# Kernel optimization log

Measured on AMD Instinct MI355X. Metric: run time of the kernel, lower is better.

The kernel has to match this reference:

```python
"""Two-layer hybrid decoder trunk (causal).

Layer 0 (even): one combined input projection feeds two parallel mixers:
  A: chunked gMLP spatial gating unit (8 channel groups x 128, chunk 128,
     lower-triangular 128x128 position mixing per group),
  B: LongNet-style dilated sliding-window attention (8 heads x 128) with
     (window, dilation) branches (128,1), (512,4), (2048,16); keys gathered by
     stride, ALiBi distance penalty, branches merged by softmax denominators.
  The outputs are concatenated and sent through one output projection.
Layer 1 (odd): stick-breaking attention (16 heads x 128), strictly causal, no
  positional encoding, swept in 128-query blocks.
Every layer: sandwich RMSNorm around the mixer and around a squared-ReLU MLP.

Input  x: (BATCH, SEQ, D_MODEL) float32
Output  : (BATCH, SEQ, D_MODEL)
"""
import jax, jax.numpy as jnp
from jax import lax

D_MODEL = 2048
BATCH = 4
SEQ = 4096
DEPTH = 2

HEAD_DIM = 128
A_WIDTH = D_MODEL // 2
A_GROUPS = A_WIDTH // 128
CHUNK = 128
B_HEADS = (D_MODEL // 2) // HEAD_DIM
B_WIDTH = B_HEADS * HEAD_DIM
DILATED_PAIRS = ((128, 1), (512, 4), (2048, 16))
ATT_BLOCK = 128
C_HEADS = D_MODEL // HEAD_DIM
C_WIDTH = C_HEADS * HEAD_DIM
D_FF = 4 * D_MODEL
N_EVEN = (DEPTH + 1) // 2
N_ODD = DEPTH // 2
RMS_EPS = 1e-6
LN_EPS = 1e-5


def rmsnorm(x, g):
    xf = x.astype(jnp.float32)
    y = xf * lax.rsqrt(jnp.mean(xf * xf, axis=-1, keepdims=True) + RMS_EPS)
    return (y * g.astype(jnp.float32)).astype(x.dtype)


def layernorm(x, g, b):
    xf = x.astype(jnp.float32)
    mu = jnp.mean(xf, axis=-1, keepdims=True)
    var = jnp.mean(jnp.square(xf - mu), axis=-1, keepdims=True)
    y = (xf - mu) * lax.rsqrt(var + LN_EPS)
    return (y * g.astype(jnp.float32) + b.astype(jnp.float32)).astype(x.dtype)


def alibi_slopes(n):
    return jnp.exp2(-8.0 * (jnp.arange(n, dtype=jnp.float32) + 1.0) / n)


def spatial_gating_unit(u, v, ln_g, ln_b, w_s, b_s):
    """u, v: (B, T, A_WIDTH); w_s: (G, CHUNK, CHUNK); b_s: (G, CHUNK)."""
    bsz, t, _ = v.shape
    v = layernorm(v, ln_g, ln_b)
    vg = v.reshape(bsz, t // CHUNK, CHUNK, A_GROUPS, A_WIDTH // A_GROUPS)
    w = jnp.tril(w_s).astype(v.dtype)
    mixed = jnp.einsum('gij,bcjgd->bcigd', w, vg) + b_s.T.astype(v.dtype)[None, None, :, :, None]
    return u * mixed.reshape(bsz, t, A_WIDTH)


def dilated_branch(q, k, v, window, dilation, slopes):
    """Causal dilated sliding window. q (pre-scaled), k, v: (B, T, H, dh).
    Query t attends t - j*dilation, j = 0..window/dilation. Positions are
    regrouped by residue mod dilation (gather by stride); inside each strided
    subsequence this is a banded window of window/dilation previous keys.
    Returns normalised output (B,T,H,dh) float32 and log-denominator (B,T,H)."""
    bsz, t, h, dh = q.shape
    blk = ATT_BLOCK
    win_sub = window // dilation
    period = dilation * blk
    tp = -(-t // period) * period
    pad = tp - t
    sub_len = tp // dilation
    nb = sub_len // blk

    def to_sub(a):
        a = jnp.pad(a, ((0, 0), (0, pad), (0, 0), (0, 0)))
        a = a.reshape(bsz, sub_len, dilation, h, dh).transpose(0, 2, 3, 1, 4)
        return a.reshape(bsz, dilation, h, nb, blk, dh)

    qs, ks, vs = to_sub(q), to_sub(k), to_sub(v)

    def with_prev(a):
        prev = jnp.concatenate([jnp.zeros_like(a[:, :, :, :1]), a[:, :, :, :-1]], axis=3)
        return jnp.concatenate([prev, a], axis=4)

    kw, vw = with_prev(ks), with_prev(vs)
    s = jnp.einsum('brhnqe,brhnke->brhnqk', qs, kw).astype(jnp.float32)

    qi = jnp.arange(blk)[:, None]
    kj = jnp.arange(2 * blk)[None, :]
    dist = qi + blk - kj
    band = (dist >= 0) & (dist <= win_sub)
    first = (jnp.arange(nb) == 0)[:, None, None] & (kj < blk)[None]
    valid = band[None] & ~first
    bias = -slopes[:, None, None] * (dist * dilation).astype(jnp.float32)[None]
    s = s + bias[None, None, :, None]
    s = jnp.where(valid[None, None, None], s, -jnp.inf)
    m = jnp.max(s, axis=-1, keepdims=True)
    p = jnp.exp(s - m)
    den = jnp.sum(p, axis=-1, keepdims=True)
    o = jnp.einsum('brhnqk,brhnke->brhnqe', p, vw.astype(jnp.float32)) / den
    lse = (m + jnp.log(den))[..., 0]

    o = o.reshape(bsz, dilation, h, sub_len, dh).transpose(0, 3, 1, 2, 4).reshape(bsz, tp, h, dh)[:, :t]
    lse = lse.reshape(bsz, dilation, h, sub_len).transpose(0, 3, 1, 2).reshape(bsz, tp, h)[:, :t]
    return o, lse


def dilated_mixture(q, k, v):
    slopes = alibi_slopes(q.shape[2])
    outs, lses = [], []
    for window, dilation in DILATED_PAIRS:
        o, lse = dilated_branch(q, k, v, window, dilation, slopes)
        outs.append(o)
        lses.append(lse)
    wts = jax.nn.softmax(jnp.stack(lses, axis=0), axis=0)
    o = jnp.sum(wts[..., None] * jnp.stack(outs, axis=0), axis=0)
    return o.astype(q.dtype)


def gmlp_dilated_layer(h, w_in, ln_g, ln_b, w_s, b_s, w_out):
    bsz, t, _ = h.shape
    z = h @ w_in
    u, va, q, k, vb = jnp.split(z, [A_WIDTH, 2 * A_WIDTH, 2 * A_WIDTH + B_WIDTH, 2 * A_WIDTH + 2 * B_WIDTH], axis=-1)
    a_out = spatial_gating_unit(jax.nn.gelu(u, approximate=False), jax.nn.gelu(va, approximate=False), ln_g, ln_b, w_s, b_s)
    q = q.reshape(bsz, t, B_HEADS, HEAD_DIM) * (HEAD_DIM ** -0.5)
    k = k.reshape(bsz, t, B_HEADS, HEAD_DIM)
    vb = vb.reshape(bsz, t, B_HEADS, HEAD_DIM)
    b_out = dilated_mixture(q, k, vb).reshape(bsz, t, B_WIDTH)
    return jnp.concatenate([a_out, b_out], axis=-1) @ w_out


def stick_breaking_attention(q, k, v):
    """q (pre-scaled), k, v: (B, H, T, dh). A[t,s] = beta_ts * prod_{s<j<t}(1-beta_tj), s < t."""
    bsz, h, t, dh = q.shape
    nb = t // ATT_BLOCK
    qb = q.reshape(bsz, h, nb, ATT_BLOCK, dh).transpose(2, 0, 1, 3, 4)
    kpos = jnp.arange(t)

    def block(args):
        qblk, start = args
        z = jnp.einsum('bhqe,bhke->bhqk', qblk, k).astype(jnp.float32)
        qpos = start + jnp.arange(ATT_BLOCK)
        causal = kpos[None, :] < qpos[:, None]
        log_1m_beta = jnp.where(causal, jax.nn.log_sigmoid(-z), 0.0)
        rev = lax.cumsum(log_1m_beta, axis=3, reverse=True)
        excl = jnp.concatenate([rev[..., 1:], jnp.zeros_like(rev[..., :1])], axis=-1)
        a = jnp.where(causal, jnp.exp(jax.nn.log_sigmoid(z) + excl), 0.0)
        return jnp.einsum('bhqk,bhke->bhqe', a.astype(v.dtype), v)

    o = lax.map(block, (qb, jnp.arange(nb) * ATT_BLOCK))
    return o.transpose(1, 0, 3, 2, 4).reshape(bsz, t, h * dh)


def stick_breaking_layer(h, w_in, w_out):
    bsz, t, _ = h.shape
    q, k, v = jnp.split(h @ w_in, 3, axis=-1)
    def heads(a):
        return a.reshape(bsz, t, C_HEADS, HEAD_DIM).transpose(0, 2, 1, 3)
    o = stick_breaking_attention(heads(q) * (HEAD_DIM ** -0.5), heads(k), heads(v))
    return o @ w_out


def squared_relu_mlp(h, w1, w2):
    return jnp.square(jax.nn.relu(h @ w1)) @ w2


def setup_inputs(seed: int = 0) -> dict:
    key = jax.random.key(seed)
    ks = jax.random.split(key, 16)
    f32 = jnp.float32
    def nrm(k, shape, scale):
        return jax.random.normal(k, shape, f32) * scale
    def gain(k, shape):
        return 1.0 + 0.02 * jax.random.normal(k, shape, f32)
    return {
        "x": jax.random.normal(ks[0], (BATCH, SEQ, D_MODEL), f32),
        "norm_pre_mix": gain(ks[1], (DEPTH, D_MODEL)),
        "norm_post_mix": gain(ks[2], (DEPTH, D_MODEL)),
        "norm_pre_ffn": gain(ks[3], (DEPTH, D_MODEL)),
        "norm_post_ffn": gain(ks[4], (DEPTH, D_MODEL)),
        "ab_w_in": nrm(ks[5], (N_EVEN, D_MODEL, 2 * A_WIDTH + 3 * B_WIDTH), D_MODEL ** -0.5),
        "sgu_ln_g": gain(ks[6], (N_EVEN, A_WIDTH)),
        "sgu_ln_b": nrm(ks[7], (N_EVEN, A_WIDTH), 0.02),
        "sgu_w": nrm(ks[8], (N_EVEN, A_GROUPS, CHUNK, CHUNK), CHUNK ** -0.5),
        "sgu_b": 1.0 + nrm(ks[9], (N_EVEN, A_GROUPS, CHUNK), 0.1),
        "ab_w_out": nrm(ks[10], (N_EVEN, A_WIDTH + B_WIDTH, D_MODEL), (A_WIDTH + B_WIDTH) ** -0.5),
        "sb_w_in": nrm(ks[11], (N_ODD, D_MODEL, 3 * C_WIDTH), D_MODEL ** -0.5),
        "sb_w_out": nrm(ks[12], (N_ODD, C_WIDTH, D_MODEL), C_WIDTH ** -0.5),
        "ffn_w1": nrm(ks[13], (DEPTH, D_MODEL, D_FF), D_MODEL ** -0.5),
        "ffn_w2": nrm(ks[14], (DEPTH, D_FF, D_MODEL), D_FF ** -0.5),
    }


def reference(x, norm_pre_mix, norm_post_mix, norm_pre_ffn, norm_post_ffn,
              ab_w_in, sgu_ln_g, sgu_ln_b, sgu_w, sgu_b, ab_w_out,
              sb_w_in, sb_w_out, ffn_w1, ffn_w2):
    for layer in range(DEPTH):
        h = rmsnorm(x, norm_pre_mix[layer])
        i = layer // 2
        if layer % 2 == 0:
            y = gmlp_dilated_layer(h, ab_w_in[i], sgu_ln_g[i], sgu_ln_b[i], sgu_w[i], sgu_b[i], ab_w_out[i])
        else:
            y = stick_breaking_layer(h, sb_w_in[i], sb_w_out[i])
        x = x + rmsnorm(y, norm_post_mix[layer])
        h = rmsnorm(x, norm_pre_ffn[layer])
        y = squared_relu_mlp(h, ffn_w1[layer], ffn_w2[layer])
        x = x + rmsnorm(y, norm_post_ffn[layer])
    return x
```

## Files before the change

kernel.hip:

```cpp
#include <hip/hip_runtime.h>
#include <hip/hip_cooperative_groups.h>
#include <cstdio>
#include <cstdint>
#define GAS __attribute__((address_space(1)))
__device__ __forceinline__ int opaque_tid() { int t = (int)threadIdx.x; asm volatile("" : "+v"(t)); return t; }
namespace pg8 {
#define PG8_LAS __attribute__((address_space(3)))
typedef unsigned short bf16_t;
typedef short bf16x8 __attribute__((ext_vector_type(8)));
typedef float f32x4 __attribute__((ext_vector_type(4)));
typedef unsigned u32x4 __attribute__((ext_vector_type(4)));
constexpr int BM = 256, BK = 64, HALF = 128, HTB = HALF * BK * 2  , STAGE_BYTES = 8 * HTB, NXCD = 8, WGM = 4;

__host__ __device__ __forceinline__ int lds_byte(int r, int c) { const int st = (r >> 4) * 2 + (c >> 5), rr = r & 15, cc = c & 31, ob = rr * 64 + cc * 2; return st * 1024 + (ob ^ (((ob >> 9) & 1) << 5)); }
__host__ __device__ __forceinline__ void stage_rc(int b, int& R, int& C) { const int st = b / 1024, sb = b % 1024, swz = sb ^ (((sb >> 9) & 1) << 5); R = (st >> 1) * 16 + swz / 64; C = (st & 1) * 32 + (swz % 64) / 2; }
__host__ __device__ __forceinline__ int perm32(int rho) { const int n = rho >> 4, i = rho & 15; return 8 * (i >> 2) + 4 * n + (i & 3); }

struct Unit { int pm, pn; };
struct Gemm { const GAS bf16_t* A; const GAS bf16_t* Bt; int M, N, K; };

struct StaticOrder {
    int nM, nN, nwg, G, c, wgm, rev;
    __host__ __device__ void init(int M, int N, int G_, int c_, int wgm_ = WGM, int rev_ = 0) { nM = M / BM; nN = N / BM; nwg = nM * nN; G = G_; c = c_; wgm = wgm_; rev = rev_; }
    __host__ __device__ bool next(int i, Unit& u) const {
// ... 209 lines not shown
typedef unsigned u32x4 __attribute__((ext_vector_type(4)));
constexpr int SHM_V = 16384, SHM_K = 16384;
#define KSWZ(row, colB) ((row) * 256 + ((colB) ^ (((row) & 7) << 4)))
#define SBAR() __builtin_amdgcn_sched_barrier(0)
__device__ __forceinline__ int v_st(int k, int c) { const int kk = (k & ~0xC) | ((k & 4) << 1) | ((k & 8) >> 1); return ((kk >> 3) * 4 + (c >> 5)) * 512 + ((kk & 7) * 32 + (c & 31)) * 2; }
__device__ __forceinline__ int v_rd_base(int lane) { return ((lane & 3) << 3) | (((lane >> 2) & 3) << 6) | (((lane >> 4) & 1) << 5) | (((lane >> 5) & 1) << 8); }
__device__ __forceinline__ int crow(int r, int hi) { return (r & 3) + 8 * (r >> 2) + 4 * hi; }
__device__ __forceinline__ unsigned cvtpk(float lo, float hi) { unsigned r; asm volatile("v_cvt_pk_bf16_f32 %0, %1, %2" : "=v"(r) : "v"(lo), "v"(hi)); return r; }

__device__ __forceinline__ void qkt(f32x16& p0, f32x16& p1, const ALAS char* Kb, int r32, int hi, const bf16x8* qr) {
    p0 = f32x16{}; p1 = f32x16{};
    const ALAS char* kb[4];
#pragma unroll
    for (int dd = 0; dd < 4; ++dd) kb[dd] = Kb + KSWZ(r32, (dd * 16 + hi * 8) * 2);
#ifdef ATT_PRIO
    __builtin_amdgcn_s_setprio(1);
#endif
#pragma unroll
    for (int d0 = 0; d0 < 8; ++d0) { const ALAS char* a = kb[d0 & 3] + (d0 >> 2) * 128;
        bf16x8 b0 = *reinterpret_cast<const ALAS bf16x8*>(a);
        bf16x8 b1 = *reinterpret_cast<const ALAS bf16x8*>(a + 32 * 256);
        p0 = __builtin_amdgcn_mfma_f32_32x32x16_bf16(b0, qr[d0], p0, 0, 0, 0);
        p1 = __builtin_amdgcn_mfma_f32_32x32x16_bf16(b1, qr[d0], p1, 0, 0, 0); }
#ifdef ATT_PRIO
    __builtin_amdgcn_s_setprio(0);
#endif
}
__device__ __forceinline__ void pv_tile(f32x16* o, int vb, bf16x8 pa0, bf16x8 pa1, bf16x8 pa2, bf16x8 pa3) {
#define TRRD(dst, off) asm volatile("ds_read_b64_tr_b16 %0, %1 offset:%2" : "=&v"(dst) : "v"(vb), "i"(off) : "memory")
#define PV_D0(d0) do { s16x4 l0, l1, l2, l3, h0, h1, h2, h3; constexpr int b_ = (d0) * 512; \
        TRRD(l0, b_); TRRD(h0, b_ + 2048); TRRD(l1, b_ + 4096); TRRD(h1, b_ + 6144); TRRD(l2, b_ + 8192); TRRD(h2, b_ + 10240); TRRD(l3, b_ + 12288); TRRD(h3, b_ + 14336); \
        asm volatile("s_waitcnt lgkmcnt(0)" ::: "memory"); SBAR(); \
        o[d0] = __builtin_amdgcn_mfma_f32_32x32x16_bf16(pa0, (bf16x8){l0[0], l0[1], l0[2], l0[3], h0[0], h0[1], h0[2], h0[3]}, o[d0], 0, 0, 0); \
        o[d0] = __builtin_amdgcn_mfma_f32_32x32x16_bf16(pa1, (bf16x8){l1[0], l1[1], l1[2], l1[3], h1[0], h1[1], h1[2], h1[3]}, o[d0], 0, 0, 0); \
        o[d0] = __builtin_amdgcn_mfma_f32_32x32x16_bf16(pa2, (bf16x8){l2[0], l2[1], l2[2], l2[3], h2[0], h2[1], h2[2], h2[3]}, o[d0], 0, 0, 0); \
        o[d0] = __builtin_amdgcn_mfma_f32_32x32x16_bf16(pa3, (bf16x8){l3[0], l3[1], l3[2], l3[3], h3[0], h3[1], h3[2], h3[3]}, o[d0], 0, 0, 0); } while (0)
#ifdef ATT_PRIO
    __builtin_amdgcn_s_setprio(1);
#endif
    PV_D0(0); PV_D0(1); PV_D0(2); PV_D0(3);
#ifdef ATT_PRIO
    __builtin_amdgcn_s_setprio(0);
#endif
#undef PV_D0
#undef TRRD
}
__device__ __forceinline__ float swap_sum(float x) { auto rr = __builtin_amdgcn_permlane32_swap(__float_as_uint(x), __float_as_uint(x), false, false); return __uint_as_float(rr[0]) + __uint_as_float(rr[1]); }
__device__ __forceinline__ float swap_max(float x) { auto rr = __builtin_amdgcn_permlane32_swap(__float_as_uint(x), __float_as_uint(x), false, false); return fmaxf(__uint_as_float(rr[0]), __uint_as_float(rr[1])); }
#define PK4(P, B_, OUT) do { unsigned a0 = cvtpk(P[B_+0], P[B_+1]), a1 = cvtpk(P[B_+2], P[B_+3]); \
        unsigned b0 = cvtpk(P[B_+4], P[B_+5]), b1 = cvtpk(P[B_+6], P[B_+7]); \
        auto r0 = __builtin_amdgcn_permlane32_swap(a0, b0, false, false); auto r1 = __builtin_amdgcn_permlane32_swap(a1, b1, false, false); \
        u32x4 w = {r0[0], r1[0], r0[1], r1[1]}; OUT = *reinterpret_cast<bf16x8*>(&w); } while (0)

struct UnitP { const GAS bf16* Q; const GAS bf16* K; const GAS bf16* V; size_t pitch; GAS bf16* O; size_t opitch; GAS float* lse; int lse_stride; int P0; float slope2; };
struct Seam { bf16x8 qr[8]; bf16x8 s0, s1, s2, s3; };
template <int MODE> __device__ __forceinline__ int first_tile(int P0) { if (MODE == 0) { const int lowk = P0 - 128; return lowk > 0 ? lowk / 64 : 0; } else return (P0 + 254) / 64; }
template <int MODE> __device__ __forceinline__ void attn_prefetch(const UnitP& u, Seam& S, int tid) {
    const int wid = __builtin_amdgcn_readfirstlane(tid >> 6), lane = tid & 63, r32 = lane & 31, hi = lane >> 5;
    const int qpos = u.P0 + 32 * wid + r32, sr = tid >> 4, sc = (tid & 15) * 8, kb = first_tile<MODE>(u.P0) * 64;
#pragma unroll
    for (int d0 = 0; d0 < 8; ++d0) S.qr[d0] = *(const GAS bf16x8*)(u.Q + (size_t)qpos * u.pitch + d0 * 16 + hi * 8);
    const GAS bf16* k_ = u.K + (size_t)(kb + sr) * u.pitch + sc; const GAS bf16* v_ = u.V + (size_t)(kb + sr) * u.pitch + sc;
    S.s0 = *(const GAS bf16x8*)k_; S.s1 = *(const GAS bf16x8*)(k_ + 32 * u.pitch); S.s2 = *(const GAS bf16x8*)v_; S.s3 = *(const GAS bf16x8*)(v_ + 32 * u.pitch);
}
template <int MODE>
__device__ __forceinline__ void attn_unit(ALAS char* lds, const UnitP& u, bool has_next, const UnitP& nx, Seam& S) {
    const GAS bf16* Kp = u.K; const GAS bf16* Vp = u.V; const size_t pitch = u.pitch; GAS bf16* Op = u.O; const size_t opitch = u.opitch; GAS float* lsep = u.lse; const int lse_stride = u.lse_stride, P0 = u.P0; const float slope2 = u.slope2;
    const int tid = opaque_tid(), wid = __builtin_amdgcn_readfirstlane(tid >> 6), lane = tid & 63, r32 = lane & 31, hi = lane >> 5;
    const int qlo = P0 + 32 * wid, qpos = qlo + r32;
    ALAS char* V_lds = lds; ALAS char* K_lds = lds + 2 * SHM_V;
    ALAS float* wsf = (ALAS float*)(lds + 2 * SHM_V + 2 * SHM_K) + wid * 64; ALAS float* li_l = wsf; ALAS float* al_l = wsf + 32;
    const int sr = tid >> 4, sc = (tid & 15) * 8, vst0 = v_st(sr, sc), vst1 = v_st(32 + sr, sc), kws = KSWZ(sr, sc * 2);
    const int vb0 = (int)(unsigned)(size_t)V_lds + v_rd_base(lane);
    int NT, tbase, tstep;
    if (MODE == 0) { const int jlo = first_tile<0>(P0); const int jhi = (P0 + 255) / 64; NT = jhi - jlo + 1; tbase = jlo; tstep = 1; }
    else { const int jhi = first_tile<1>(P0); NT = jhi + 1; tbase = jhi; tstep = -1; }
    bf16x8 (&qr)[8] = S.qr;
    bf16x8& sa0 = S.s0; bf16x8& sa1 = S.s1; bf16x8& sa2 = S.s2; bf16x8& sa3 = S.s3;
#define SLOAD(S_, kb_) do { const GAS bf16* k_ = Kp + (size_t)((kb_) + sr) * pitch + sc; const GAS bf16* v_ = Vp + (size_t)((kb_) + sr) * pitch + sc; \
        S_##0 = *(const GAS bf16x8*)k_; S_##1 = *(const GAS bf16x8*)(k_ + 32 * pitch); S_##2 = *(const GAS bf16x8*)v_; S_##3 = *(const GAS bf16x8*)(v_ + 32 * pitch); } while (0)
#define SWRITE(S_, bf_) do { *(ALAS bf16x8*)(K_lds + (bf_) * SHM_K + kws) = S_##0; *(ALAS bf16x8*)(K_lds + (bf_) * SHM_K + kws + 32 * 256) = S_##1; \
        *(ALAS bf16x8*)(V_lds + (bf_) * SHM_V + vst0) = S_##2; *(ALAS bf16x8*)(V_lds + (bf_) * SHM_V + vst1) = S_##3; } while (0)
#define TILE(i_) ((tbase + tstep * (i_)) * 64)
    SWRITE(sa, 0);
    __syncthreads();
    f32x16 o[4] = {};
    float m_reg = -1e30f, l_reg = 0.f, carry = 1.f;
    ALAS int* flg = (ALAS int*)(lds + 2 * SHM_V + 2 * SHM_K + 2048);
    bool alive = true;
    auto step = [&](const int i, const int buf) __attribute__((always_inline)) {
        const int kb = TILE(i);
        alive = (MODE == 0) ? true : (__any(carry != 0.f) != 0);
        const bool act = (MODE == 0) ? (kb <= qlo + 31 && kb + 63 >= qlo - 128) : (kb < qlo + 31 && alive);
        if (act) {
            f32x16 p0, p1; bf16x8 pa0, pa1, pa2, pa3;
            qkt(p0, p1, K_lds + buf * SHM_K, r32, hi, qr);
#if defined(ATT_PROBE) && ATT_PROBE == 1
            asm volatile("" : "+v"(p0), "+v"(p1)); qkt(p0, p1, K_lds + buf * SHM_K, r32, hi, qr);
#endif
            const int dqb = qpos - kb - 4 * hi;
            if (MODE == 0) {
                const float NEG = -__builtin_inff();
#pragma unroll
                for (int r = 0; r < 16; ++r) { const int c = (r & 3) + 8 * (r >> 2); const int d0_ = dqb - c, d1_ = d0_ - 32;
                    p0[r] = ((unsigned)d0_ <= 128u) ? fmaf(-slope2, (float)d0_, p0[r]) : NEG;
                    p1[r] = ((unsigned)d1_ <= 128u) ? fmaf(-slope2, (float)d1_, p1[r]) : NEG; }
                float pmax = p0[0];
#pragma unroll
                for (int r = 1; r < 16; ++r) pmax = fmaxf(pmax, p0[r]);
#pragma unroll
                for (int r = 0; r < 16; ++r) pmax = fmaxf(pmax, p1[r]);
                pmax = swap_max(pmax);
                const float mn = fmaxf(m_reg, pmax), alpha = __builtin_amdgcn_exp2f(m_reg - mn); m_reg = mn;
                float ps = 0.f;
#pragma unroll
                for (int r = 0; r < 16; ++r) { p0[r] = __builtin_amdgcn_exp2f(p0[r] - mn); ps += p0[r]; }
#pragma unroll
                for (int r = 0; r < 16; ++r) { p1[r] = __builtin_amdgcn_exp2f(p1[r] - mn); ps += p1[r]; }
                ps = swap_sum(ps);
                l_reg = l_reg * alpha + ps;
                if (__any(alpha < 1.f)) { if (hi == 0) al_l[r32] = alpha; asm volatile("s_waitcnt lgkmcnt(0)" ::: "memory");
#pragma unroll
                    for (int d_ = 0; d_ < 4; ++d_)
#pragma unroll
                        for (int r = 0; r < 16; ++r) o[d_][r] *= al_l[crow(r, hi)]; }
            } else {
                const bool need_mask = kb + 63 >= qlo;
                f32x16 U0, U1;
#pragma unroll
                for (int r = 0; r < 16; ++r) { U0[r] = __builtin_amdgcn_rcpf(1.f + __builtin_amdgcn_exp2f(p0[r])); U1[r] = __builtin_amdgcn_rcpf(1.f + __builtin_amdgcn_exp2f(p1[r])); }
                if (need_mask) {
#pragma unroll
                    for (int r = 0; r < 16; ++r) { const int c = (r & 3) + 8 * (r >> 2); if (dqb - c <= 0) U0[r] = 1.f; if (dqb - c - 32 <= 0) U1[r] = 1.f; } }
#pragma unroll
                for (int r = 0; r < 16; ++r) { p0[r] = 1.f - U0[r]; p1[r] = 1.f - U1[r]; }
                float T[8], part[8];
#pragma unroll
                for (int G = 0; G < 8; ++G) { const int b = 4 * (G & 3); float g;
                    if (G < 4) { const float t2 = U0[b + 3], t1 = t2 * U0[b + 2], t0 = t1 * U0[b + 1]; g = t0 * U0[b]; U0[b + 2] = t2; U0[b + 1] = t1; U0[b] = t0; }
                    else       { const float t2 = U1[b + 3], t1 = t2 * U1[b + 2], t0 = t1 * U1[b + 1]; g = t0 * U1[b]; U1[b + 2] = t2; U1[b + 1] = t1; U1[b] = t0; }
                    auto rr = __builtin_amdgcn_permlane32_swap(__float_as_uint(g), __float_as_uint(g), false, false);
                    const float glo = __uint_as_float(rr[0]), ghi = __uint_as_float(rr[1]);
                    T[G] = glo * ghi; part[G] = hi ? 1.f : ghi; }
                float run = carry;
#pragma unroll
                for (int G = 7; G >= 0; --G) { const int b = 4 * (G & 3); const float F = run * part[G];
                    if (G < 4) { p0[b + 3] *= F; p0[b + 2] *= F * U0[b + 2]; p0[b + 1] *= F * U0[b + 1]; p0[b] *= F * U0[b]; }
                    else       { p1[b + 3] *= F; p1[b + 2] *= F * U1[b + 2]; p1[b + 1] *= F * U1[b + 1]; p1[b] *= F * U1[b]; }
                    run *= T[G]; }
                carry = run;
            }
            PK4(p0, 0, pa0); PK4(p0, 8, pa1); PK4(p1, 0, pa2); PK4(p1, 8, pa3);
            SBAR();
            pv_tile(o, vb0 + buf * SHM_V, pa0, pa1, pa2, pa3);
#if defined(ATT_PROBE) && ATT_PROBE == 2
            { bf16x8 z = {}; asm volatile("" : "+v"(z)); pv_tile(o, vb0 + buf * SHM_V, z, z, z, z); }
#endif
        }
    };
#if defined(ATT_PROBE) && ATT_PROBE == 3
#define VOTE_X() __syncthreads()
#else
#define VOTE_X()
#endif
#define VOTE(i_) ({ VOTE_X(); bool go_ = true; if (MODE == 1) { if (lane == 0) flg[((i_) & 1) * 8 + wid] = alive ? 1 : 0; __syncthreads(); go_ = __any(flg[((i_) & 1) * 8 + (lane & 7)] != 0) != 0; } else __syncthreads(); go_; })
    for (int i = 0; i < NT; ++i) {
        if (i + 1 < NT) SLOAD(sa, TILE(i + 1));
        step(i, i & 1);
        if (i + 1 < NT) SWRITE(sa, (i & 1) ^ 1);
        if (!VOTE(i)) break;
    }
    if (has_next) attn_prefetch<MODE>(nx, S, tid);
#undef VOTE
#undef TILE
#undef SLOAD
#undef SWRITE
    float rli[16];
    if (MODE == 0) {
        if (hi == 0) { li_l[r32] = l_reg; lsep[(size_t)qpos * lse_stride] = m_reg + __builtin_amdgcn_logf(l_reg); }
        asm volatile("s_waitcnt lgkmcnt(0)" ::: "memory");
#pragma unroll
        for (int r = 0; r < 16; ++r) rli[r] = __builtin_amdgcn_rcpf(li_l[crow(r, hi)]);
    } else {
#pragma unroll
        for (int r = 0; r < 16; ++r) rli[r] = 1.f;
    }
    GAS bf16* Ow = Op + (size_t)qlo * opitch;
#if defined(ATT_PROBE) && ATT_PROBE == 4
    for (int rep_ = 0; rep_ < 2; ++rep_)
#endif
    {
        ALAS unsigned short* ot = (ALAS unsigned short*)(lds + wid * 8192);
#pragma unroll
        for (int r = 0; r < 16; ++r) { const int orow = crow(r, hi);
#pragma unroll
            for (int d0 = 0; d0 < 4; ++d0) { const float v = o[d0][r] * rli[r]; ot[orow * 128 + d0 * 32 + r32] = (unsigned short)cvtpk(v, v); } }
        asm volatile("s_waitcnt lgkmcnt(0)" ::: "memory");
#pragma unroll
        for (int i = 0; i < 8; ++i) { const int row = i * 4 + (lane >> 4), ch = lane & 15;
            const u32x4 w = *(const ALAS u32x4*)(ot + row * 128 + ch * 8);
            *(GAS u32x4*)(Ow + (size_t)row * opitch + ch * 8) = w; }
    }
    __syncthreads();
}
}

#ifndef MK_N_LAUNCHES
#define MK_N_LAUNCHES 1
#endif
constexpr int NWAVES = 8;
constexpr int BATCH = 4, SEQ = 4096, DM = 2048, DFF = 8192, M = BATCH * SEQ;
constexpr int NIN0 = 5120, NQKV = 6144;
constexpr float RMS_EPS = 1e-6f, LN_EPS = 1e-5f;
constexpr float QSCALE = 0.08838834764831845f * 1.4426950408889634f;
constexpr size_t MiB = 1u << 20;
constexpr size_t WS_WIN = 2 * MiB, WS_WOUT = 22 * MiB, WS_W1_0 = 30 * MiB, WS_W2_0 = 62 * MiB;
constexpr size_t WS_SBIN = 2 * MiB, WS_SBOUT = 26 * MiB, WS_W1_1 = 34 * MiB, WS_W2_1 = 66 * MiB;
constexpr size_t WS_RX = 1 * MiB;
constexpr size_t WS_XR = 98 * MiB;
constexpr size_t WS_YH = 162 * MiB;
constexpr size_t WS_BIG = 226 * MiB;
constexpr size_t WS_END = 482 * MiB;
constexpr int LDS_BYTES = 147456;
constexpr int N_PHASES = 16;

// ... 80 lines not shown
        __builtin_amdgcn_s_waitcnt(0);
        unsigned nloc = b.st[0], nx = b.st[1];
        if (nloc == 0u) { xcd_barrier_complete(bar, b.x, nloc, nx); b.st[0] = nloc; b.st[1] = nx; }
        const unsigned old = xb_add(&bar[XB_XSUB(b.x)], 1u);
        const unsigned gen = old / nloc;
        if (old + 1u == (gen + 1u) * nloc) {
            __builtin_amdgcn_fence(__ATOMIC_RELEASE, "agent");
            asm volatile("s_waitcnt vmcnt(0)" ::: "memory");
            const unsigned og = xb_add(&bar[XB_TOP], 1u);
            const unsigned tg = og / nx;
            if (og + 1u == (tg + 1u) * nx) xb_add(&bar[XB_TOPGEN], 1u);
            else XB_SPIN(xb_ld(&bar[XB_TOPGEN]) == tg, bar);
            __builtin_amdgcn_fence(__ATOMIC_ACQUIRE, "agent");
            xb_add(&bar[XB_XGEN(b.x)], 1u);
            asm volatile("s_waitcnt vmcnt(0)" ::: "memory");
        } else {
            XB_SPIN(xb_ld(&bar[XB_XGEN(b.x)]) == gen, bar);
            __builtin_amdgcn_fence(__ATOMIC_ACQUIRE, "agent");
            asm volatile("s_waitcnt vmcnt(0)" ::: "memory");
        }
    }
    __syncthreads();
}

struct Args { const float* in[15]; float* out; unsigned char* ws; int ph_lo, ph_hi; };

__global__ void __launch_bounds__(NWAVES * 64, 2) mk_fwd(Args args) {
    extern __shared__ __attribute__((aligned(16))) unsigned char lds_raw[];
    LAS unsigned char* lds = (LAS unsigned char*)lds_raw;
#ifdef LAYOUT_SHIFT
    asm volatile("s_nop 0\n s_nop 0\n s_nop 0\n s_nop 0\n s_nop 0\n s_nop 0\n s_nop 0\n s_nop 0\n s_nop 0\n s_nop 0\n s_nop 0\n s_nop 0\n s_nop 0\n s_nop 0\n s_nop 0\n s_nop 0\n s_nop 0");
#endif
    const int G = gridDim.x, bx = blockIdx.x;
    const int vcu = (G % 8 == 0) ? (bx % 8) * (G / 8) + bx / 8 : bx;
    volatile LAS unsigned* xst = (volatile LAS unsigned*)(lds + 139264);
    if (threadIdx.x < 2) xst[threadIdx.x] = 0u;
    __syncthreads();
    unsigned* barw = (unsigned*)args.ws;
    XcdBarrier xbar; xbar.bar = barw; xbar.x = 0; xbar.st = xst;
    const float* x_in = args.in[0];
    float* out = args.out;

#ifdef TEST_PH
    { const int ph = TEST_PH;
#else
    for (int ph = args.ph_lo; ph < args.ph_hi; ++ph) {
#endif
#ifndef PROBE_MASK
#define PROBE_MASK 0
#endif
        for (int rep = 0; rep < (((PROBE_MASK >> ph) & 1) ? 2 : 1); ++rep) {
        const int tid = opaque_tid(), lane = tid & 63, wave = __builtin_amdgcn_readfirstlane(tid >> 6);
        const int gw = vcu * NWAVES + wave, NGW = G * NWAVES;
        int vq = vcu; asm volatile("" : "+s"(vq));
        unsigned long long wsv = (unsigned long long)args.ws; asm volatile("" : "+s"(wsv));
        GAS unsigned char* ws = (GAS unsigned char*)wsv;
        GAS bf16* YH = (GAS bf16*)(ws + WS_YH);
        GAS bf16* Z = (GAS bf16*)(ws + WS_BIG);
        GAS bf16* CAT = (GAS bf16*)(ws + WS_BIG + 160 * MiB);
        GAS float* LSE = (GAS float*)(ws + WS_BIG + 224 * MiB);
        GAS bf16* OB4 = (GAS bf16*)(ws + WS_YH);
        GAS bf16* OB16 = (GAS bf16*)(ws + WS_YH + 32 * MiB);
        GAS bf16* ABUF = (GAS bf16*)(ws + WS_BIG);
        GAS bf16* QKV = (GAS bf16*)(ws + WS_BIG);
        GAS bf16* OBUF = (GAS bf16*)(ws + WS_BIG + 192 * MiB);
        if (ph == 0) {
            if (bx == 0) for (int i = tid; i < XCD_BAR_WORDS; i += NWAVES * 64) barw[i] = 0u;
            LAS float* scr = (LAS float*)(lds + wave * 16640);
            constexpr int I0 = (DM / 64) * (NIN0 / 64), I1 = (DM / 64) * (DM / 64), I4 = (DM / 64) * (DFF / 64), I5 = (DFF / 64) * (DM / 64);
            constexpr int NITEMS = I0 + I1 + I4 + I5;
            for (int it = gw; it < NITEMS; it += NGW) {
                int r = it;
                if (r < I0) { p0_transpose_item(args.in[5], DM, NIN0, (GAS bf16*)(ws + WS_WIN), scr, r, lane, args.in[1]); continue; } r -= I0;
                if (r < I1) { p0_transpose_item(args.in[10], DM, DM, (GAS bf16*)(ws + WS_WOUT), scr, r, lane); continue; } r -= I1;
                if (r < I4) { p0_transpose_item(args.in[13], DM, DFF, (GAS bf16*)(ws + WS_W1_0), scr, r, lane, args.in[3]); continue; } r -= I4;
                p0_transpose_item(args.in[14], DFF, DM, (GAS bf16*)(ws + WS_W2_0), scr, r, lane);
            }
            GAS bf16* XR0 = (GAS bf16*)(ws + WS_XR); GAS float* RX0 = (GAS float*)(ws + WS_RX);
            for (int m = gw; m < M; m += NGW) {
                const float* xr = x_in + (size_t)m * DM + lane * 8; f32x4 v[8]; float ss = 0.f;
#pragma unroll
                for (int j = 0; j < 4; ++j) { v[2 * j] = __builtin_nontemporal_load((const f32x4*)(xr + 512 * j)); v[2 * j + 1] = __builtin_nontemporal_load((const f32x4*)(xr + 512 * j + 4)); }
#pragma unroll
                for (int j = 0; j < 8; ++j) ss += (v[j].x * v[j].x + v[j].y * v[j].y) + (v[j].z * v[j].z + v[j].w * v[j].w);
                const float rs = 1.f / sqrtf(wave_sum(ss) * (1.f / DM) + RMS_EPS);
                if (lane == 0) RX0[m] = rs;
#pragma unroll
                for (int j = 0; j < 4; ++j) { const f32x4 a = v[2 * j], b = v[2 * j + 1];
                    v4u o; o.x = pk2(a.x, a.y); o.y = pk2(a.z, a.w); o.z = pk2(b.x, b.y); o.w = pk2(b.z, b.w);
                    *(GAS v4u*)(XR0 + (size_t)m * DM + lane * 8 + 512 * j) = o; }
            }
        } else if (ph == 1 || ph == 4 || ph == 6 || ph == 7 || ph == 9 || ph == 11 || ph == 13 || ph == 14) {
            pg8::Gemm g; pg8::EpiGen E; E.gelu_tiles = 0; E.sc_lo = 0; E.sc_hi = 0; E.sc = 1.f; E.relu2 = 0; E.rs = nullptr;
            const GAS bf16* XRA = (const GAS bf16*)(ws + WS_XR); const GAS float* RXA = (const GAS float*)(ws + WS_RX);
            if (ph == 1)       { g = pg8::Gemm{XRA, (const GAS bf16*)(ws + WS_WIN), M, NIN0, DM}; E.rs = RXA; E.O = Z; E.ldc = NIN0; E.gelu_tiles = 8; E.sc_lo = 8; E.sc_hi = 12; E.sc = QSCALE; }
            else if (ph == 4)  { g = pg8::Gemm{CAT, (const GAS bf16*)(ws + WS_WOUT), M, DM, DM}; E.O = YH; E.ldc = DM; }
            else if (ph == 6)  { g = pg8::Gemm{XRA, (const GAS bf16*)(ws + WS_W1_0), M, DFF, DM}; E.rs = RXA; E.O = ABUF; E.ldc = DFF; E.relu2 = 1; }
            else if (ph == 7)  { g = pg8::Gemm{ABUF, (const GAS bf16*)(ws + WS_W2_0), M, DM, DFF}; E.O = YH; E.ldc = DM; }
            else if (ph == 9)  { g = pg8::Gemm{XRA, (const GAS bf16*)(ws + WS_SBIN), M, NQKV, DM}; E.rs = RXA; E.O = QKV; E.ldc = NQKV; E.sc_lo = 0; E.sc_hi = 8; E.sc = QSCALE; }
            else if (ph == 11) { g = pg8::Gemm{OBUF, (const GAS bf16*)(ws + WS_SBOUT), M, DM, DM}; E.O = YH; E.ldc = DM; }
            else if (ph == 13) { g = pg8::Gemm{XRA, (const GAS bf16*)(ws + WS_W1_1), M, DFF, DM}; E.rs = RXA; E.O = ABUF; E.ldc = DFF; E.relu2 = 1; }
            else               { g = pg8::Gemm{ABUF, (const GAS bf16*)(ws + WS_W2_1), M, DM, DFF}; E.O = YH; E.ldc = DM; }
            #ifndef WGM_FFN1
#define WGM_FFN1 4
#endif
#ifndef WGM_IN
#define WGM_IN 4
#endif
            #ifdef ALT_XCD_MAP
            const int cmap = (bx / 32) + (bx % 32) * 8;
#else
            const int cmap = bx;
#endif
            #ifndef REV_MASK
#define REV_MASK 16512
#endif
            pg8::StaticOrder S; S.init(g.M, g.N, G, cmap, (g.N == DFF) ? WGM_FFN1 : ((g.N == DM) ? 4 : WGM_IN), (REV_MASK >> ph) & 1);
            #ifndef GEMM_ALIGN
#define GEMM_ALIGN true
#endif
#ifndef GEMM_SP2
#define GEMM_SP2 true
#endif
            pg8::gemm_phase<pg8::EpiGen, pg8::StaticOrder, GEMM_ALIGN, GEMM_SP2>(lds, g, S, E);
        } else if (ph == 2) {
            auto mk = [&](int it) __attribute__((always_inline)) { att::UnitP u;
                const int br = it / 512, rem = it % 512, b = rem / 128, h = (rem / 16) % 8, w = rem % 16;
                const int r = (br == 0) ? 1 : (br == 1 ? 4 : 16), nqb = 16 / r, rho = w / nqb, qb = w % nqb;
                u.Q = Z + (size_t)(b * SEQ + rho) * NIN0 + 2048 + h * 128; u.K = u.Q + 1024; u.V = u.Q + 2048; u.pitch = (size_t)r * NIN0;
                if (br == 0) { u.O = CAT + (size_t)(b * SEQ + rho) * DM + 1024 + h * 128; u.opitch = (size_t)r * DM; }
                else { u.O = (br == 1 ? OB4 : OB16) + (size_t)(b * SEQ + rho) * 1024 + h * 128; u.opitch = (size_t)r * 1024; }
                u.lse = LSE + (size_t)br * M * 8 + (size_t)(b * SEQ + rho) * 8 + h; u.lse_stride = r * 8; u.P0 = qb * 256;
                u.slope2 = exp2f(-(float)(h + 1)) * (float)r * 1.4426950408889634f; return u; };
            att::Seam S; att::UnitP cur = mk(vq < 1536 ? vq : 1535);
            att::attn_prefetch<0>(cur, S, tid);
            for (int it = vq; it < 1536; it += G) { const bool hn = it + G < 1536; const att::UnitP nx = hn ? mk(it + G) : cur;
                att::attn_unit<0>((LAS char*)lds, cur, hn, nx, S); cur = nx; }
        } else if (ph == 3) {
            LAS bf16* Wt = (LAS bf16*)lds;
            LAS bf16* Vt = (LAS bf16*)(lds + 34816);
            LAS float* stat = (LAS float*)(lds + 69632);
            const float* ln_g = args.in[6]; const float* ln_b = args.in[7]; const float* sw = args.in[8]; const float* sb = args.in[9];
            for (int v = vcu; v < 2 * (M / 128); v += G) {
                const int u = v >> 1, half = v & 1;
                const int R0 = u * 128;
                {
                    const int row = tid >> 2, q = tid & 3; const GAS bf16* p = Z + (size_t)(R0 + row) * NIN0 + 1024 + q * 256; float s = 0.f, s2 = 0.f;
#pragma unroll 4
                    for (int j = 0; j < 32; ++j) { const v4u w = *(const GAS v4u*)(p + j * 8);
                        const float a0 = bflo(w.x), a1 = bfhi(w.x), a2 = bflo(w.y), a3 = bfhi(w.y), a4 = bflo(w.z), a5 = bfhi(w.z), a6 = bflo(w.w), a7 = bfhi(w.w);
                        s += ((a0 + a1) + (a2 + a3)) + ((a4 + a5) + (a6 + a7)); s2 += ((a0 * a0 + a1 * a1) + (a2 * a2 + a3 * a3)) + ((a4 * a4 + a5 * a5) + (a6 * a6 + a7 * a7)); }
                    s += __shfl_xor(s, 1); s += __shfl_xor(s, 2); s2 += __shfl_xor(s2, 1); s2 += __shfl_xor(s2, 2);
                    const float mu = s * (1.f / 1024.f), var = fmaxf(s2 * (1.f / 1024.f) - mu * mu, 0.f);
                    if (q == 0) { stat[row * 2] = mu; stat[row * 2 + 1] = 1.f / sqrtf(var + LN_EPS); }
                }
                __syncthreads();
                for (int gg = 0; gg < 4; ++gg) { const int g = half * 4 + gg;
                    {
                        const int i = tid >> 2, c0 = (tid & 3) * 32; const float* wp = sw + ((size_t)g * 128 + i) * 128 + c0;
#pragma unroll
                        for (int j = 0; j < 4; ++j) { const f32x4 a = *(const f32x4*)(wp + 8 * j), b = *(const f32x4*)(wp + 8 * j + 4); const int c = c0 + 8 * j;
                            v4u o; o.x = pk2(c + 0 <= i ? a.x : 0.f, c + 1 <= i ? a.y : 0.f); o.y = pk2(c + 2 <= i ? a.z : 0.f, c + 3 <= i ? a.w : 0.f);
                            o.z = pk2(c + 4 <= i ? b.x : 0.f, c + 5 <= i ? b.y : 0.f); o.w = pk2(c + 6 <= i ? b.z : 0.f, c + 7 <= i ? b.w : 0.f);
                            *(LAS v4u*)(Wt + i * 136 + c) = o; }
                    }
                    {
                        const int j = tid >> 2, d0 = (tid & 3) * 32; const GAS bf16* p = Z + (size_t)(R0 + j) * NIN0 + 1024 + g * 128 + d0;
                        const float mu = stat[j * 2], rs = stat[j * 2 + 1];
#pragma unroll
                        for (int c = 0; c < 4; ++c) { const v4u w = *(const GAS v4u*)(p + 8 * c); const unsigned ww[4] = {w.x, w.y, w.z, w.w};
#pragma unroll
                            for (int e = 0; e < 4; ++e) { const int d = d0 + 8 * c + 2 * e;
                                const float v0 = (bflo(ww[e]) - mu) * rs * ln_g[g * 128 + d] + ln_b[g * 128 + d], v1 = (bfhi(ww[e]) - mu) * rs * ln_g[g * 128 + d + 1] + ln_b[g * 128 + d + 1];
                                Vt[d * 136 + j] = (bf16)f2bf(v0); Vt[(d + 1) * 136 + j] = (bf16)f2bf(v1); } }
                    }
                    __syncthreads();
                    {
                        const int fr = lane & 15, fq = lane >> 4; f32x4 acc[8];
#pragma unroll
                        for (int nt = 0; nt < 8; ++nt) acc[nt] = (f32x4){0.f, 0.f, 0.f, 0.f};
#pragma unroll
                        for (int ks = 0; ks < 4; ++ks) { const bf16x8 a = *(const LAS bf16x8*)(Wt + (16 * wave + fr) * 136 + ks * 32 + fq * 8);
#pragma unroll
                            for (int nt = 0; nt < 8; ++nt) { const bf16x8 b = *(const LAS bf16x8*)(Vt + (nt * 16 + fr) * 136 + ks * 32 + fq * 8);
                                acc[nt] = __builtin_amdgcn_mfma_f32_16x16x32_bf16(b, a, acc[nt], 0, 0, 0); } }
                        const int i = 16 * wave + fr; const float bias = sb[g * 128 + i];
#pragma unroll
                        for (int nt = 0; nt < 8; ++nt) { const int d = nt * 16 + 4 * fq; const v2u uu = *(const GAS v2u*)(Z + (size_t)(R0 + i) * NIN0 + g * 128 + d);
                            v2u o; o.x = pk2(bflo(uu.x) * (acc[nt][0] + bias), bfhi(uu.x) * (acc[nt][1] + bias)); o.y = pk2(bflo(uu.y) * (acc[nt][2] + bias), bfhi(uu.y) * (acc[nt][3] + bias));
                            *(GAS v2u*)(CAT + (size_t)(R0 + i) * DM + g * 128 + d) = o; }
                    }
                    __syncthreads();
                }
                {
                    const int row = R0 + (tid >> 2), q = tid & 3;
                    { const int h = half * 4 + q;
                        const float l0 = LSE[(size_t)row * 8 + h], l1 = LSE[(size_t)M * 8 + (size_t)row * 8 + h], l2 = LSE[(size_t)2 * M * 8 + (size_t)row * 8 + h];
                        const float mx = fmaxf(l0, fmaxf(l1, l2)); float w0 = exp2f(l0 - mx), w1 = exp2f(l1 - mx), w2 = exp2f(l2 - mx); const float inv = 1.f / (w0 + w1 + w2); w0 *= inv; w1 *= inv; w2 *= inv;
                        GAS bf16* c = CAT + (size_t)row * DM + 1024 + h * 128; const GAS bf16* o4 = OB4 + (size_t)row * 1024 + h * 128; const GAS bf16* o16 = OB16 + (size_t)row * 1024 + h * 128;
#pragma unroll 4
                        for (int d = 0; d < 128; d += 8) { const v4u a = *(const GAS v4u*)(c + d), b = *(const GAS v4u*)(o4 + d), e = *(const GAS v4u*)(o16 + d);
                            v4u o; o.x = pk2(w0 * bflo(a.x) + w1 * bflo(b.x) + w2 * bflo(e.x), w0 * bfhi(a.x) + w1 * bfhi(b.x) + w2 * bfhi(e.x));
                            o.y = pk2(w0 * bflo(a.y) + w1 * bflo(b.y) + w2 * bflo(e.y), w0 * bfhi(a.y) + w1 * bfhi(b.y) + w2 * bfhi(e.y));
                            o.z = pk2(w0 * bflo(a.z) + w1 * bflo(b.z) + w2 * bflo(e.z), w0 * bfhi(a.z) + w1 * bfhi(b.z) + w2 * bfhi(e.z));
                            o.w = pk2(w0 * bflo(a.w) + w1 * bflo(b.w) + w2 * bflo(e.w), w0 * bfhi(a.w) + w1 * bfhi(b.w) + w2 * bfhi(e.w));
                            *(GAS v4u*)(c + d) = o; } }
                }
                __syncthreads();
            }
        } else if (ph == 10) {
            auto mk = [&](int q) __attribute__((always_inline)) { att::UnitP u;
                const int it = (vq + G * (q >> 1)) % 512, bh = it / 8, xq = it % 8, b = bh / 16, h = bh % 16;
                u.Q = QKV + (size_t)(b * SEQ) * NQKV + h * 128; u.K = u.Q + 2048; u.V = u.Q + 4096; u.pitch = (size_t)NQKV;
                u.O = OBUF + (size_t)(b * SEQ) * DM + h * 128; u.opitch = (size_t)DM; u.lse = nullptr; u.lse_stride = 0; u.P0 = ((q & 1) ? xq : 15 - xq) * 256; u.slope2 = 0.f; return u; };
            const int nq = 2 * ((512 - vq + G - 1) / G);
            att::Seam S; att::UnitP cur = mk(0);
            att::attn_prefetch<1>(cur, S, tid);
            for (int q = 0; q < nq; ++q) { const bool hn = q + 1 < nq; const att::UnitP nx = hn ? mk(q + 1) : cur;
                att::attn_unit<1>((LAS char*)lds, cur, hn, nx, S); cur = nx; }
        } else {
            const float* gpost; const float* gnext;
            if (ph == 5)       { gpost = args.in[2];      gnext = args.in[3]; }
            else if (ph == 8)  { gpost = args.in[4];      gnext = args.in[1] + DM; }
            else if (ph == 12) { gpost = args.in[2] + DM; gnext = args.in[3] + DM; }
            else               { gpost = args.in[4] + DM; gnext = nullptr; }
            GAS bf16* XR = (GAS bf16*)(ws + WS_XR);
            if (ph == 8) {
                LAS float* scr = (LAS float*)(lds + wave * 16640);
                constexpr int I2 = (DM / 64) * (NQKV / 64), I3 = (DM / 64) * (DM / 64), I4 = (DM / 64) * (DFF / 64), I5 = (DFF / 64) * (DM / 64);
                constexpr int NITEMS = I2 + I3 + I4 + I5;
                for (int it = gw; it < NITEMS; it += NGW) {
                    int r = it;
                    if (r < I2) { p0_transpose_item(args.in[11], DM, NQKV, (GAS bf16*)(ws + WS_SBIN), scr, r, lane, args.in[1] + DM); continue; } r -= I2;
                    if (r < I3) { p0_transpose_item(args.in[12], DM, DM, (GAS bf16*)(ws + WS_SBOUT), scr, r, lane); continue; } r -= I3;
                    if (r < I4) { p0_transpose_item(args.in[13] + (size_t)DM * DFF, DM, DFF, (GAS bf16*)(ws + WS_W1_1), scr, r, lane, args.in[3] + DM); continue; } r -= I4;
                    p0_transpose_item(args.in[14] + (size_t)DM * DFF, DFF, DM, (GAS bf16*)(ws + WS_W2_1), scr, r, lane);
                }
            }
            for (int m = gw; m < M; m += NGW) {
                GAS bf16* yr = YH + (size_t)m * DM + lane * 8; GAS bf16* xr = XR + (size_t)m * DM + lane * 8;
                f32x4 v[8]; v4u yw[4]; float ssy = 0.f;
#pragma unroll
                for (int j = 0; j < 4; ++j) yw[j] = __builtin_nontemporal_load((const GAS v4u*)(yr + 512 * j));
#pragma unroll
                for (int j = 0; j < 4; ++j) { const v4u w = __builtin_nontemporal_load((const GAS v4u*)(xr + 512 * j));
                    v[2 * j] = (f32x4){bflo(w.x), bfhi(w.x), bflo(w.y), bfhi(w.y)}; v[2 * j + 1] = (f32x4){bflo(w.z), bfhi(w.z), bflo(w.w), bfhi(w.w)}; }
                f32x4 y[8];
#pragma unroll
                for (int j = 0; j < 4; ++j) { y[2 * j] = (f32x4){bflo(yw[j].x), bfhi(yw[j].x), bflo(yw[j].y), bfhi(yw[j].y)}; y[2 * j + 1] = (f32x4){bflo(yw[j].z), bfhi(yw[j].z), bflo(yw[j].w), bfhi(yw[j].w)}; }
#pragma unroll
                for (int j = 0; j < 8; ++j) ssy += (y[j].x * y[j].x + y[j].y * y[j].y) + (y[j].z * y[j].z + y[j].w * y[j].w);
                const float ry = 1.f / sqrtf(wave_sum(ssy) * (1.f / DM) + RMS_EPS);
                float ssx = 0.f;
#pragma unroll
                for (int j = 0; j < 8; ++j) { const f32x4 gp = *(const f32x4*)(gpost + lane * 8 + 512 * (j >> 1) + 4 * (j & 1)); v[j] = v[j] + y[j] * ry * gp;
                    ssx += (v[j].x * v[j].x + v[j].y * v[j].y) + (v[j].z * v[j].z + v[j].w * v[j].w); }
                if (gnext) {
#pragma unroll
                    for (int j = 0; j < 4; ++j) { v4u o; o.x = pk2(v[2 * j].x, v[2 * j].y); o.y = pk2(v[2 * j].z, v[2 * j].w); o.z = pk2(v[2 * j + 1].x, v[2 * j + 1].y); o.w = pk2(v[2 * j + 1].z, v[2 * j + 1].w);
                        *(GAS v4u*)(xr + 512 * j) = o; }
                    const float rx = 1.f / sqrtf(wave_sum(ssx) * (1.f / DM) + RMS_EPS);
                    if (lane == 0) ((GAS float*)(ws + WS_RX))[m] = rx;
                } else {
                    float* orow = out + (size_t)m * DM + lane * 8;
#pragma unroll
                    for (int j = 0; j < 8; ++j) __builtin_nontemporal_store(v[j], (f32x4*)(orow + 512 * (j >> 1) + 4 * (j & 1)));
                }
            }
        }
        if (PROBE_MASK) __syncthreads();
        }
        if (ph + 1 < args.ph_hi) {
// ... 31 lines not shown
```

Baseline: 3.210 ms.

## Drop cross-unit attention prefetch, add optional deeper K/V pipeline and lazy rescale

Removes the seam structure that prefetched the next attention unit's Q and first K/V tile during the tail of the current unit, so each unit now loads its own Q and first tile at the start. It adds a compile-time DEEP_MASK option for a two-register-set K/V pipeline, which is off by default. It also adds a lazy online-softmax rescale in the dilated attention: the running max is only updated when some lane's new max exceeds it by more than 8. This saves exp work and the rescale of the accumulator, at the risk of larger exponent values. Losing the cross-unit prefetch exposes load latency at the start of every unit.

```diff
diff --git a/kernel.hip b/kernel.hip
--- a/kernel.hip
+++ b/kernel.hip
@@ -285,20 +285,9 @@
         auto r0 = __builtin_amdgcn_permlane32_swap(a0, b0, false, false); auto r1 = __builtin_amdgcn_permlane32_swap(a1, b1, false, false); \
         u32x4 w = {r0[0], r1[0], r0[1], r1[1]}; OUT = *reinterpret_cast<bf16x8*>(&w); } while (0)
 
-struct UnitP { const GAS bf16* Q; const GAS bf16* K; const GAS bf16* V; size_t pitch; GAS bf16* O; size_t opitch; GAS float* lse; int lse_stride; int P0; float slope2; };
-struct Seam { bf16x8 qr[8]; bf16x8 s0, s1, s2, s3; };
-template <int MODE> __device__ __forceinline__ int first_tile(int P0) { if (MODE == 0) { const int lowk = P0 - 128; return lowk > 0 ? lowk / 64 : 0; } else return (P0 + 254) / 64; }
-template <int MODE> __device__ __forceinline__ void attn_prefetch(const UnitP& u, Seam& S, int tid) {
-    const int wid = __builtin_amdgcn_readfirstlane(tid >> 6), lane = tid & 63, r32 = lane & 31, hi = lane >> 5;
-    const int qpos = u.P0 + 32 * wid + r32, sr = tid >> 4, sc = (tid & 15) * 8, kb = first_tile<MODE>(u.P0) * 64;
-#pragma unroll
-    for (int d0 = 0; d0 < 8; ++d0) S.qr[d0] = *(const GAS bf16x8*)(u.Q + (size_t)qpos * u.pitch + d0 * 16 + hi * 8);
-    const GAS bf16* k_ = u.K + (size_t)(kb + sr) * u.pitch + sc; const GAS bf16* v_ = u.V + (size_t)(kb + sr) * u.pitch + sc;
-    S.s0 = *(const GAS bf16x8*)k_; S.s1 = *(const GAS bf16x8*)(k_ + 32 * u.pitch); S.s2 = *(const GAS bf16x8*)v_; S.s3 = *(const GAS bf16x8*)(v_ + 32 * u.pitch);
-}
 template <int MODE>
-__device__ __forceinline__ void attn_unit(ALAS char* lds, const UnitP& u, bool has_next, const UnitP& nx, Seam& S) {
-    const GAS bf16* Kp = u.K; const GAS bf16* Vp = u.V; const size_t pitch = u.pitch; GAS bf16* Op = u.O; const size_t opitch = u.opitch; GAS float* lsep = u.lse; const int lse_stride = u.lse_stride, P0 = u.P0; const float slope2 = u.slope2;
+__device__ __forceinline__ void attn_unit(ALAS char* lds, const GAS bf16* Qp, const GAS bf16* Kp, const GAS bf16* Vp, size_t pitch,
+                                          GAS bf16* Op, size_t opitch, GAS float* lsep, int lse_stride, int P0, float slope2) {
     const int tid = opaque_tid(), wid = __builtin_amdgcn_readfirstlane(tid >> 6), lane = tid & 63, r32 = lane & 31, hi = lane >> 5;
     const int qlo = P0 + 32 * wid, qpos = qlo + r32;
     ALAS char* V_lds = lds; ALAS char* K_lds = lds + 2 * SHM_V;
@@ -306,17 +295,31 @@
     const int sr = tid >> 4, sc = (tid & 15) * 8, vst0 = v_st(sr, sc), vst1 = v_st(32 + sr, sc), kws = KSWZ(sr, sc * 2);
     const int vb0 = (int)(unsigned)(size_t)V_lds + v_rd_base(lane);
     int NT, tbase, tstep;
-    if (MODE == 0) { const int jlo = first_tile<0>(P0); const int jhi = (P0 + 255) / 64; NT = jhi - jlo + 1; tbase = jlo; tstep = 1; }
-    else { const int jhi = first_tile<1>(P0); NT = jhi + 1; tbase = jhi; tstep = -1; }
-    bf16x8 (&qr)[8] = S.qr;
-    bf16x8& sa0 = S.s0; bf16x8& sa1 = S.s1; bf16x8& sa2 = S.s2; bf16x8& sa3 = S.s3;
-#define SLOAD(S_, kb_) do { const GAS bf16* k_ = Kp + (size_t)((kb_) + sr) * pitch + sc; const GAS bf16* v_ = Vp + (size_t)((kb_) + sr) * pitch + sc; \
-        S_##0 = *(const GAS bf16x8*)k_; S_##1 = *(const GAS bf16x8*)(k_ + 32 * pitch); S_##2 = *(const GAS bf16x8*)v_; S_##3 = *(const GAS bf16x8*)(v_ + 32 * pitch); } while (0)
-#define SWRITE(S_, bf_) do { *(ALAS bf16x8*)(K_lds + (bf_) * SHM_K + kws) = S_##0; *(ALAS bf16x8*)(K_lds + (bf_) * SHM_K + kws + 32 * 256) = S_##1; \
-        *(ALAS bf16x8*)(V_lds + (bf_) * SHM_V + vst0) = S_##2; *(ALAS bf16x8*)(V_lds + (bf_) * SHM_V + vst1) = S_##3; } while (0)
+    if (MODE == 0) { const int lowk = P0 - 128; const int jlo = lowk > 0 ? lowk / 64 : 0; const int jhi = (P0 + 255) / 64; NT = jhi - jlo + 1; tbase = jlo; tstep = 1; }
+    else { const int jhi = (P0 + 254) / 64; NT = jhi + 1; tbase = jhi; tstep = -1; }
+    bf16x8 qr[8];
+#pragma unroll
+    for (int d0 = 0; d0 < 8; ++d0) qr[d0] = *(const GAS bf16x8*)(Qp + (size_t)qpos * pitch + d0 * 16 + hi * 8);
+    bf16x8 sa0, sa1, sa2, sa3, sb0, sb1, sb2, sb3;
+#define SLOAD(S, kb_) do { const GAS bf16* k_ = Kp + (size_t)((kb_) + sr) * pitch + sc; const GAS bf16* v_ = Vp + (size_t)((kb_) + sr) * pitch + sc; \
+        S##0 = *(const GAS bf16x8*)k_; S##1 = *(const GAS bf16x8*)(k_ + 32 * pitch); S##2 = *(const GAS bf16x8*)v_; S##3 = *(const GAS bf16x8*)(v_ + 32 * pitch); } while (0)
+#define SWRITE(S, bf_) do { *(ALAS bf16x8*)(K_lds + (bf_) * SHM_K + kws) = S##0; *(ALAS bf16x8*)(K_lds + (bf_) * SHM_K + kws + 32 * 256) = S##1; \
+        *(ALAS bf16x8*)(V_lds + (bf_) * SHM_V + vst0) = S##2; *(ALAS bf16x8*)(V_lds + (bf_) * SHM_V + vst1) = S##3; } while (0)
 #define TILE(i_) ((tbase + tstep * (i_)) * 64)
+#ifndef DEEP_MASK
+#define DEEP_MASK 0
+#endif
+    constexpr bool DEEP = ((DEEP_MASK >> MODE) & 1) != 0;
+    SLOAD(sa, TILE(0)); if (DEEP && NT > 1) SLOAD(sb, TILE(1));
     SWRITE(sa, 0);
     __syncthreads();
+#if defined(ATT_PROBE) && ATT_PROBE == 5
+    asm volatile("" ::: "memory");
+#pragma unroll
+    for (int d0 = 0; d0 < 8; ++d0) { qr[d0] = *(const GAS bf16x8*)(Qp + (size_t)qpos * pitch + d0 * 16 + hi * 8); asm volatile("" : "+v"(qr[d0])); }
+    SLOAD(sa, TILE(0)); asm volatile("s_waitcnt vmcnt(0)" ::: "memory"); SWRITE(sa, 0);
+    __syncthreads();
+#endif
     f32x16 o[4] = {};
     float m_reg = -1e30f, l_reg = 0.f, carry = 1.f;
     ALAS int* flg = (ALAS int*)(lds + 2 * SHM_V + 2 * SHM_K + 2048);
@@ -344,7 +347,8 @@
 #pragma unroll
                 for (int r = 0; r < 16; ++r) pmax = fmaxf(pmax, p1[r]);
                 pmax = swap_max(pmax);
-                const float mn = fmaxf(m_reg, pmax), alpha = __builtin_amdgcn_exp2f(m_reg - mn); m_reg = mn;
+                float mn, alpha;
+                if (__all(pmax - m_reg <= 8.f)) { mn = m_reg; alpha = 1.f; } else { mn = fmaxf(m_reg, pmax); alpha = __builtin_amdgcn_exp2f(m_reg - mn); m_reg = mn; }
                 float ps = 0.f;
 #pragma unroll
                 for (int r = 0; r < 16; ++r) { p0[r] = __builtin_amdgcn_exp2f(p0[r] - mn); ps += p0[r]; }
@@ -397,13 +401,24 @@
 #define VOTE_X()
 #endif
 #define VOTE(i_) ({ VOTE_X(); bool go_ = true; if (MODE == 1) { if (lane == 0) flg[((i_) & 1) * 8 + wid] = alive ? 1 : 0; __syncthreads(); go_ = __any(flg[((i_) & 1) * 8 + (lane & 7)] != 0) != 0; } else __syncthreads(); go_; })
-    for (int i = 0; i < NT; ++i) {
-        if (i + 1 < NT) SLOAD(sa, TILE(i + 1));
-        step(i, i & 1);
-        if (i + 1 < NT) SWRITE(sa, (i & 1) ^ 1);
-        if (!VOTE(i)) break;
-    }
-    if (has_next) attn_prefetch<MODE>(nx, S, tid);
+    if (!DEEP) {
+        for (int i = 0; i < NT; ++i) {
+            if (i + 1 < NT) SLOAD(sa, TILE(i + 1));
+            step(i, i & 1);
+            if (i + 1 < NT) SWRITE(sa, (i & 1) ^ 1);
+            if (!VOTE(i)) break;
+        }
+    } else
+    for (int i = 0; i < NT; i += 2) {
+        if (i + 2 < NT) SLOAD(sa, TILE(i + 2));
+        step(i, 0);
+        if (i + 1 < NT) SWRITE(sb, 1);
+        if (!VOTE(i) || i + 1 >= NT) break;
+        if (i + 3 < NT) SLOAD(sb, TILE(i + 3));
+        step(i + 1, 1);
+        if (i + 2 < NT) SWRITE(sa, 0);
+        if (!VOTE(i + 1)) break;
+    }
 #undef VOTE
 #undef TILE
 #undef SLOAD
@@ -590,7 +605,6 @@
         for (int rep = 0; rep < (((PROBE_MASK >> ph) & 1) ? 2 : 1); ++rep) {
         const int tid = opaque_tid(), lane = tid & 63, wave = __builtin_amdgcn_readfirstlane(tid >> 6);
         const int gw = vcu * NWAVES + wave, NGW = G * NWAVES;
-        int vq = vcu; asm volatile("" : "+s"(vq));
         unsigned long long wsv = (unsigned long long)args.ws; asm volatile("" : "+s"(wsv));
         GAS unsigned char* ws = (GAS unsigned char*)wsv;
         GAS bf16* YH = (GAS bf16*)(ws + WS_YH);
@@ -662,18 +676,17 @@
 #endif
             pg8::gemm_phase<pg8::EpiGen, pg8::StaticOrder, GEMM_ALIGN, GEMM_SP2>(lds, g, S, E);
         } else if (ph == 2) {
-            auto mk = [&](int it) __attribute__((always_inline)) { att::UnitP u;
+            for (int it = vcu; it < 1536; it += G) {
                 const int br = it / 512, rem = it % 512, b = rem / 128, h = (rem / 16) % 8, w = rem % 16;
                 const int r = (br == 0) ? 1 : (br == 1 ? 4 : 16), nqb = 16 / r, rho = w / nqb, qb = w % nqb;
-                u.Q = Z + (size_t)(b * SEQ + rho) * NIN0 + 2048 + h * 128; u.K = u.Q + 1024; u.V = u.Q + 2048; u.pitch = (size_t)r * NIN0;
-                if (br == 0) { u.O = CAT + (size_t)(b * SEQ + rho) * DM + 1024 + h * 128; u.opitch = (size_t)r * DM; }
-                else { u.O = (br == 1 ? OB4 : OB16) + (size_t)(b * SEQ + rho) * 1024 + h * 128; u.opitch = (size_t)r * 1024; }
-                u.lse = LSE + (size_t)br * M * 8 + (size_t)(b * SEQ + rho) * 8 + h; u.lse_stride = r * 8; u.P0 = qb * 256;
-                u.slope2 = exp2f(-(float)(h + 1)) * (float)r * 1.4426950408889634f; return u; };
-            att::Seam S; att::UnitP cur = mk(vq < 1536 ? vq : 1535);
-            att::attn_prefetch<0>(cur, S, tid);
-            for (int it = vq; it < 1536; it += G) { const bool hn = it + G < 1536; const att::UnitP nx = hn ? mk(it + G) : cur;
-                att::attn_unit<0>((LAS char*)lds, cur, hn, nx, S); cur = nx; }
+                const GAS bf16* Qp = Z + (size_t)(b * SEQ + rho) * NIN0 + 2048 + h * 128;
+                GAS bf16* Op; size_t opitch;
+                if (br == 0) { Op = CAT + (size_t)(b * SEQ + rho) * DM + 1024 + h * 128; opitch = (size_t)r * DM; }
+                else { Op = (br == 1 ? OB4 : OB16) + (size_t)(b * SEQ + rho) * 1024 + h * 128; opitch = (size_t)r * 1024; }
+                GAS float* lsep = LSE + (size_t)br * M * 8 + (size_t)(b * SEQ + rho) * 8 + h;
+                const float slope2 = exp2f(-(float)(h + 1)) * (float)r * 1.4426950408889634f;
+                att::attn_unit<0>((LAS char*)lds, Qp, Qp + 1024, Qp + 2048, (size_t)r * NIN0, Op, opitch, lsep, r * 8, qb * 256, slope2);
+            }
         } else if (ph == 3) {
             LAS bf16* Wt = (LAS bf16*)lds;
             LAS bf16* Vt = (LAS bf16*)(lds + 34816);
@@ -747,15 +760,13 @@
                 __syncthreads();
             }
         } else if (ph == 10) {
-            auto mk = [&](int q) __attribute__((always_inline)) { att::UnitP u;
-                const int it = (vq + G * (q >> 1)) % 512, bh = it / 8, xq = it % 8, b = bh / 16, h = bh % 16;
-                u.Q = QKV + (size_t)(b * SEQ) * NQKV + h * 128; u.K = u.Q + 2048; u.V = u.Q + 4096; u.pitch = (size_t)NQKV;
-                u.O = OBUF + (size_t)(b * SEQ) * DM + h * 128; u.opitch = (size_t)DM; u.lse = nullptr; u.lse_stride = 0; u.P0 = ((q & 1) ? xq : 15 - xq) * 256; u.slope2 = 0.f; return u; };
-            const int nq = 2 * ((512 - vq + G - 1) / G);
-            att::Seam S; att::UnitP cur = mk(0);
-            att::attn_prefetch<1>(cur, S, tid);
-            for (int q = 0; q < nq; ++q) { const bool hn = q + 1 < nq; const att::UnitP nx = hn ? mk(q + 1) : cur;
-                att::attn_unit<1>((LAS char*)lds, cur, hn, nx, S); cur = nx; }
+            for (int it = vcu; it < 512; it += G) {
+                const int bh = it / 8, xq = it % 8, b = bh / 16, h = bh % 16;
+                const GAS bf16* Qp = QKV + (size_t)(b * SEQ) * NQKV + h * 128;
+                GAS bf16* Op = OBUF + (size_t)(b * SEQ) * DM + h * 128;
+                att::attn_unit<1>((LAS char*)lds, Qp, Qp + 2048, Qp + 4096, (size_t)NQKV, Op, (size_t)DM, nullptr, 0, (15 - xq) * 256, 0.f);
+                att::attn_unit<1>((LAS char*)lds, Qp, Qp + 2048, Qp + 4096, (size_t)NQKV, Op, (size_t)DM, nullptr, 0, xq * 256, 0.f);
+            }
         } else {
             const float* gpost; const float* gnext;
             if (ph == 5)       { gpost = args.in[2];      gnext = args.in[3]; }
```

Result: no change. 3.177 ms (-1.0%).
